# Optimization experiments

Measured on AMD Instinct MI355X. Metric: run time of the kernel, lower is better.

Reference implementation:

```python
import jax, jax.numpy as jnp
from jax import lax
import numpy as np

D_MODEL = 1024
BATCH = 8
SEQ = 2048
DEPTH = 1
DEC_BATCH = 4
DEC_SEQ = 4096

N_META = 16
EPS = 1e-6
D_FF = 2816
SSD_D_INNER = D_MODEL
SSD_HEADDIM = 64
SSD_HEADS = SSD_D_INNER // SSD_HEADDIM
SSD_GROUPS = 4
SSD_STATE = 128
SSD_CONV = 5
SSD_CHUNK = 128
SSD_GN = SSD_GROUPS * SSD_STATE
SSD_CONV_DIM = SSD_D_INNER + 2 * SSD_GN
HG_WIDTH = D_MODEL
HG_HEADDIM = 128
HG_HEADS = HG_WIDTH // HG_HEADDIM
HG_CHUNK = 64
IN_WIDTHS = (SSD_D_INNER, SSD_CONV_DIM, 2 * SSD_HEADS, HG_WIDTH, 2 * HG_WIDTH, HG_WIDTH, HG_WIDTH, 2 * D_MODEL)
IN_COLS = sum(IN_WIDTHS)


def _split_points(widths):
    pts, acc = [], 0
    for w in widths[:-1]:
        acc += w
        pts.append(acc)
    return pts


def rmsnorm(x, w):
    xf = x.astype(jnp.float32)
    y = xf * lax.rsqrt(jnp.mean(xf * xf, axis=-1, keepdims=True) + EPS)
    return (y * w.astype(jnp.float32)).astype(x.dtype)


def swiglu(h, w_gate_up, w_down):
    g, u = jnp.split(h @ w_gate_up, 2, axis=-1)
    return (jax.nn.silu(g) * u) @ w_down


def _pad_front(u, n):
    return jnp.pad(u, [(0, 0), (n, 0)] + [(0, 0)] * (u.ndim - 2))


def _flip(u):
    return jnp.flip(u, axis=1)


def depthwise_conv_centred(u, w, bias):
    c = u.shape[-1]
    y = lax.conv_general_dilated(u, w.reshape(SSD_CONV, 1, c), window_strides=(1,),
                                 padding=[(SSD_CONV // 2, SSD_CONV // 2)],
                                 dimension_numbers=('NWC', 'WIO', 'NWC'), feature_group_count=c)
    return y + bias


def ssd_chunked(x, dt, A, Bm, Cm):
    b, T, H, P = x.shape
    G, N = Bm.shape[2], Bm.shape[3]
    Hg = H // G
    Q = SSD_CHUNK
    c = T // Q
    acs = jnp.cumsum((dt * A).reshape(b, c, Q, G, Hg), axis=2)
    xdt = (x * dt[..., None]).reshape(b, c, Q, G, Hg, P)
    Bc = Bm.reshape(b, c, Q, G, N)
    Cc = Cm.reshape(b, c, Q, G, N)
    mask = jnp.tril(jnp.ones((Q, Q), dtype=bool))[:, :, None, None]
    seg = acs[:, :, :, None] - acs[:, :, None, :]
    Lm = jnp.exp(jnp.where(mask, seg, -jnp.inf))
    CB = jnp.einsum('bctgn,bcsgn->bctsg', Cc, Bc)
    y_diag = jnp.einsum('bctsg,bctsgh,bcsghp->bctghp', CB, Lm, xdt)
    decay_to_end = jnp.exp(acs[:, :, -1:] - acs)
    states = jnp.einsum('bcsgn,bcsgh,bcsghp->bcghpn', Bc, decay_to_end, xdt)
    chunk_decay = jnp.exp(acs[:, :, -1])

    def step(h, inp):
        st, dec = inp
        return dec[..., None, None] * h + st, h

    h0 = jnp.zeros((b, G, Hg, P, N), x.dtype)
    _, prev = lax.scan(step, h0, (jnp.moveaxis(states, 1, 0), jnp.moveaxis(chunk_decay, 1, 0)))
    prev = jnp.moveaxis(prev, 0, 1)
    y_off = jnp.einsum('bctgn,bcghpn,bctgh->bctghp', Cc, prev, jnp.exp(acs))
    return (y_diag + y_off).reshape(b, T, H, P)


def hgrn2_chunked(q, k, v, logf):
    b, T, H, K = q.shape
    V = v.shape[-1]
    Q = HG_CHUNK
    c = T // Q
    q = q.reshape(b, c, Q, H, K)
    k = k.reshape(b, c, Q, H, K)
    v = v.reshape(b, c, Q, H, V)
    bcs = jnp.cumsum(logf.reshape(b, c, Q, H, K), axis=2)
    ref = bcs[:, :, Q // 2:Q // 2 + 1]
    qe = q * jnp.exp(bcs - ref)
    ke = k * jnp.exp(ref - bcs)
    mask = jnp.tril(jnp.ones((Q, Q), dtype=bool))
    A = jnp.where(mask, jnp.einsum('bcthk,bcshk->bchts', qe, ke), 0.0)
    o_intra = jnp.einsum('bchts,bcshv->bcthv', A, v)
    kv = jnp.einsum('bcshk,bcshv->bchkv', k * jnp.exp(bcs[:, :, -1:] - bcs), v)
    chunk_decay = jnp.exp(bcs[:, :, -1])

    def step(S, inp):
        upd, dec = inp
        return dec[..., None] * S + upd, S

    S0 = jnp.zeros((b, H, K, V), q.dtype)
    _, prev = lax.scan(step, S0, (jnp.moveaxis(kv, 1, 0), jnp.moveaxis(chunk_decay, 1, 0)))
    prev = jnp.moveaxis(prev, 0, 1)
    o_inter = jnp.einsum('bcthk,bchkv->bcthv', q * jnp.exp(bcs), prev)
    return (o_intra + o_inter).reshape(b, T, H, V)


def ssd_branch(z, xbc, dt_raw, conv_w, conv_b, dt_bias, a_log, d_skip, norm_w):
    f32 = jnp.float32
    b, L, _ = xbc.shape
    xbc = jax.nn.silu(depthwise_conv_centred(xbc.astype(f32), conv_w.astype(f32), conv_b.astype(f32)))
    xs = xbc[..., :SSD_D_INNER].reshape(b, L, SSD_HEADS, SSD_HEADDIM)
    Bm = xbc[..., SSD_D_INNER:SSD_D_INNER + SSD_GN].reshape(b, L, SSD_GROUPS, SSD_STATE)
    Cm = xbc[..., SSD_D_INNER + SSD_GN:].reshape(b, L, SSD_GROUPS, SSD_STATE)
    dt = jax.nn.softplus(dt_raw.astype(f32).reshape(b, L, 2, SSD_HEADS) + dt_bias.astype(f32))
    A = -jnp.exp(a_log.astype(f32))
    npad = SSD_CHUNK - N_META
    xp, Bp, Cp, dtp = (_pad_front(u, npad) for u in (xs, Bm, Cm, dt))
    y_fwd = ssd_chunked(xp, dtp[:, :, 0], A[0], Bp, Cp)
    y_bwd = _flip(ssd_chunked(_flip(xp), _flip(dtp[:, :, 1]), A[1], _flip(Bp), _flip(Cp)))
    y = (y_fwd + y_bwd)[:, npad:] + d_skip.astype(f32)[:, None] * xs
    y = y.reshape(b, L, SSD_D_INNER) * jax.nn.silu(z.astype(f32))
    return rmsnorm(y, norm_w)


def hgrn2_branch(hq, hf, hi, hg, lb, norm_w):
    f32 = jnp.float32
    b, L, _ = hq.shape
    q = jax.nn.silu(hq.astype(f32)).reshape(b, L, HG_HEADS, HG_HEADDIM)
    v = hi.astype(f32).reshape(b, L, HG_HEADS, HG_HEADDIM)
    lbf = lb.astype(f32).reshape(2, HG_HEADS, HG_HEADDIM)
    f = lbf + (1.0 - lbf) * jax.nn.sigmoid(hf.astype(f32).reshape(b, L, 2, HG_HEADS, HG_HEADDIM))
    k = 1.0 - f
    logf = jnp.log(f)
    npad = HG_CHUNK - N_META
    qp, vp, kp, lfp = (_pad_front(u, npad) for u in (q, v, k, logf))
    o_fwd = hgrn2_chunked(qp, kp[:, :, 0], vp, lfp[:, :, 0])
    o_bwd = _flip(hgrn2_chunked(_flip(qp), _flip(kp[:, :, 1]), _flip(vp), _flip(lfp[:, :, 1])))
    o = (o_fwd + o_bwd)[:, npad:]
    o = o * lax.rsqrt(jnp.mean(o * o, axis=-1, keepdims=True) + EPS) * norm_w.astype(f32).reshape(HG_HEADS, HG_HEADDIM)
    return o.reshape(b, L, HG_WIDTH) * jax.nn.silu(hg.astype(f32))


def hybrid_mixer(h, w_in, conv_w, conv_b, dt_bias, a_log, d_skip, ssd_norm, ssd_w_proj,
                 lb, hg_norm, hg_w_proj, w_out):
    proj = h @ w_in
    z, xbc, dt_raw, hq, hf, hi, hg, gates = jnp.split(proj, _split_points(IN_WIDTHS), axis=-1)
    branch_a = ssd_branch(z, xbc, dt_raw, conv_w, conv_b, dt_bias, a_log, d_skip, ssd_norm) @ ssd_w_proj
    branch_b = hgrn2_branch(hq, hf, hi, hg, lb, hg_norm) @ hg_w_proj
    ga, gb = jnp.split(jax.nn.sigmoid(gates.astype(jnp.float32)), 2, axis=-1)
    merged = ga * branch_a + gb * branch_b
    return (merged @ w_out).astype(h.dtype)


def encoder_trunk(x, meta_tokens, ffn1_norm, ffn1_w_gate_up, ffn1_w_down, mix_norm, w_in,
                  ssd_conv_w, ssd_conv_b, ssd_dt_bias, ssd_a_log, ssd_d, ssd_norm, ssd_w_proj,
                  hg_lb_table, hg_norm, hg_w_proj, w_out, ffn2_norm, ffn2_w_gate_up, ffn2_w_down,
                  final_norm):
    b = x.shape[0]
    meta = jnp.broadcast_to(meta_tokens[None].astype(x.dtype), (b, N_META, x.shape[-1]))
    h = jnp.concatenate([meta, x], axis=1)
    lb_all = jnp.cumsum(jax.nn.softmax(hg_lb_table.astype(jnp.float32), axis=1), axis=1)
    for l in range(DEPTH):
        h = h + 0.5 * swiglu(rmsnorm(h, ffn1_norm[l]), ffn1_w_gate_up[l], ffn1_w_down[l])
        h = h + hybrid_mixer(rmsnorm(h, mix_norm[l]), w_in[l], ssd_conv_w[l], ssd_conv_b[l],
                             ssd_dt_bias[l], ssd_a_log[l], ssd_d[l], ssd_norm[l], ssd_w_proj[l],
                             lb_all[:, l], hg_norm[l], hg_w_proj[l], w_out[l])
        h = h + 0.5 * swiglu(rmsnorm(h, ffn2_norm[l]), ffn2_w_gate_up[l], ffn2_w_down[l])
    return rmsnorm(h, final_norm)[:, N_META:]


def setup_inputs(seed: int = 0) -> dict:
    key = jax.random.key(seed)
    ks = jax.random.split(key, 26)
    nrm = lambda k, shape, scale: jax.random.normal(k, shape, jnp.float32) * scale
    gain = lambda k, shape: 1.0 + 0.05 * jax.random.normal(k, shape, jnp.float32)
    dt0 = jnp.exp(jax.random.uniform(ks[0], (DEPTH, 2, SSD_HEADS), jnp.float32, np.log(1e-3), np.log(1e-1)))
    return {
        'x_prompt': nrm(ks[1], (BATCH, SEQ, D_MODEL), 1.0),
        'x_sample': nrm(ks[2], (DEC_BATCH, DEC_SEQ, D_MODEL), 1.0),
        'meta_tokens': nrm(ks[3], (N_META, D_MODEL), 1.0),
        'ffn1_norm': gain(ks[4], (DEPTH, D_MODEL)),
        'ffn1_w_gate_up': nrm(ks[5], (DEPTH, D_MODEL, 2 * D_FF), D_MODEL ** -0.5),
        'ffn1_w_down': nrm(ks[6], (DEPTH, D_FF, D_MODEL), D_FF ** -0.5),
        'mix_norm': gain(ks[7], (DEPTH, D_MODEL)),
        'w_in': nrm(ks[8], (DEPTH, D_MODEL, IN_COLS), D_MODEL ** -0.5),
        'ssd_conv_w': nrm(ks[9], (DEPTH, SSD_CONV, SSD_CONV_DIM), SSD_CONV ** -0.5),
        'ssd_conv_b': nrm(ks[10], (DEPTH, SSD_CONV_DIM), 0.02),
        'ssd_dt_bias': dt0 + jnp.log(-jnp.expm1(-dt0)),
        'ssd_a_log': jnp.log(jax.random.uniform(ks[11], (DEPTH, 2, SSD_HEADS), jnp.float32, 1.0, 16.0)),
        'ssd_d': gain(ks[12], (DEPTH, SSD_HEADS)),
# ... rest of the reference not shown
```

## Files before the change

kernel.hip:

```cpp
#include <hip/hip_runtime.h>
#include <hip/hip_cooperative_groups.h>
#include <cstdio>
#include <cstdint>
namespace cg = cooperative_groups;

#ifndef STAGE
#define STAGE 99
#endif

#define LAS __attribute__((address_space(3)))
typedef unsigned short bf16_t;
typedef short bf16x8 __attribute__((ext_vector_type(8)));
typedef float f32x4 __attribute__((ext_vector_type(4)));
typedef unsigned u32x4 __attribute__((ext_vector_type(4)));

constexpr int DM = 1024, DFF = 2816, NTOK = 32768, NP_ROWS = 16384;
constexpr int GROUP_ROWS = 8192, NGROUPS = 4;
constexpr float EPS = 1e-6f;
constexpr int IN_COLS = 10272;
constexpr int NPRE = 6144, NPOST = 4096;

constexpr size_t MiB = 1u << 20;
constexpr size_t WS_SS0 = 0, WS_SS1 = 128 * 1024, WS_SS2 = 256 * 1024, WS_SS3 = 384 * 1024, WS_SSM0 = 512 * 1024, WS_SSM1 = 512 * 1024 + 256, WS_LBV = 520 * 1024;
constexpr size_t WS_BAR = 640 * 1024;
// ... 200 lines not shown
                for (int n = 0; n < 2; ++n)
#pragma unroll
                    for (int i = 0; i < 4; ++i) { const float g = acc[ai][0][m][n][i] * s, up = acc[ai][1][m][n][i] * s; o[4 * n + i] = fsilu(g) * up; }
                *(u32x4*)dst = pack8(o);
            }
    }
};

template <int RES  , int OUT  >
struct EpiRes {
    static constexpr bool PERM = true;
    const float* xp; const float* xs; bf16_t* hb; float* outf; float alpha; float* ss_out; int row_base;
    __device__ __forceinline__ void operator()(const Acc& acc, const Unit& u, int wr, int wc, int fr, int fq) const {
        const int row0 = row_base + u.pm * BM + wr * 64 + fr, col0 = u.pn * BM + wc * 32 + 8 * fq;
#pragma unroll
        for (int ai = 0; ai < 2; ++ai)
#pragma unroll
            for (int m = 0; m < 4; ++m) {
                const int r = row0 + ai * HALF + m * 16; float sq = 0.f;
#pragma unroll
                for (int bj = 0; bj < 2; ++bj) {
                    const int c = col0 + bj * HALF; float res[8], v[8];
                    if (RES == 0) { const float* xr = (r < NP_ROWS ? xp + (size_t)r * DM : xs + (size_t)(r - NP_ROWS) * DM) + c; const f32x4 a = *(const f32x4*)xr, b = *(const f32x4*)(xr + 4);
                        res[0] = a[0]; res[1] = a[1]; res[2] = a[2]; res[3] = a[3]; res[4] = b[0]; res[5] = b[1]; res[6] = b[2]; res[7] = b[3]; }
                    else { const u32x4 w = *(const u32x4*)(hb + (size_t)r * DM + c); unpack8(w, res); }
#pragma unroll
                    for (int n = 0; n < 2; ++n)
#pragma unroll
                        for (int i = 0; i < 4; ++i) { const float t = res[4 * n + i] + alpha * acc[ai][bj][m][n][i]; v[4 * n + i] = t; sq += t * t; }
                    if (OUT == 0) *(u32x4*)(hb + (size_t)r * DM + c) = pack8(v);
                    else { float* o = outf + (size_t)r * DM + c; *(f32x4*)o = (f32x4){v[0], v[1], v[2], v[3]}; *(f32x4*)(o + 4) = (f32x4){v[4], v[5], v[6], v[7]}; }
                }
                sq += __shfl_xor(sq, 16); sq += __shfl_xor(sq, 32);
                if (fq == 0) atomicAdd(ss_out + r, sq);
            }
    }
};

struct EpiPre {
    static constexpr bool PERM = true;
    bf16_t* xbc; bf16_t* q; bf16_t* logf; bf16_t* v; const float* ss; const float* lbv; int grow0;
    __device__ __forceinline__ void operator()(const Acc& acc, const Unit& u, int wr, int wc, int fr, int fq) const {
        const int row0 = u.pm * BM + wr * 64 + fr, pn = u.pn;
        int mode, ld, cb; bf16_t* base;
        if (pn < 8) { mode = 0; base = xbc; ld = 2048; cb = pn * 256; }
        else if (pn < 12) { mode = 1; base = q; ld = 1024; cb = (pn - 8) * 256; }
        else if (pn < 20) { mode = 2; base = logf; ld = 2048; cb = (pn - 12) * 256; }
        else { mode = 0; base = v; ld = 1024; cb = (pn - 20) * 256; }
        const int col0 = cb + wc * 32 + 8 * fq;
#pragma unroll
        for (int ai = 0; ai < 2; ++ai)
#pragma unroll
            for (int m = 0; m < 4; ++m) {
                const int r = row0 + ai * HALF + m * 16;
                const float s = __builtin_amdgcn_rsqf(ss[grow0 + r] * (1.f / DM) + EPS);
#pragma unroll
                for (int bj = 0; bj < 2; ++bj) {
                    const int c = col0 + bj * HALF; float o[8];
#pragma unroll
                    for (int n = 0; n < 2; ++n)
#pragma unroll
                        for (int i = 0; i < 4; ++i) o[4 * n + i] = acc[ai][bj][m][n][i] * s;
                    u32x4 w;
                    if (mode == 0) w = pack8(o);
                    else if (mode == 1) {
#pragma unroll
                        for (int i = 0; i < 8; ++i) o[i] = fsilu(o[i]);
                        w = pack8(o);
                    } else {
                        const f32x4 l0 = *(const f32x4*)(lbv + c), l1 = *(const f32x4*)(lbv + c + 4);
                        const float lb[8] = {l0[0], l0[1], l0[2], l0[3], l1[0], l1[1], l1[2], l1[3]};
#pragma unroll
                        for (int i = 0; i < 8; ++i) { const float f = lb[i] + (1.f - lb[i]) * fsigmoid(o[i]); o[i] = __logf(f); }
                        w.x = pkh2(o[0], o[1]); w.y = pkh2(o[2], o[3]); w.z = pkh2(o[4], o[5]); w.w = pkh2(o[6], o[7]);
                    }
                    *(u32x4*)(base + (size_t)r * ld + c) = w;
                }
            }
    }
};

struct EpiPost {
    static constexpr bool PERM = true;
    bf16_t* zg; bf16_t* gates; const float* ss; int grow0;
    __device__ __forceinline__ void operator()(const Acc& acc, const Unit& u, int wr, int wc, int fr, int fq) const {
        const int row0 = u.pm * BM + wr * 64 + fr, pn = u.pn;
        const bool isg = pn >= 8; bf16_t* base = isg ? gates : zg; const int col0 = (isg ? pn - 8 : pn) * 256 + wc * 32 + 8 * fq;
#pragma unroll
        for (int ai = 0; ai < 2; ++ai)
#pragma unroll
            for (int m = 0; m < 4; ++m) {
                const int r = row0 + ai * HALF + m * 16;
                const float s = __builtin_amdgcn_rsqf(ss[grow0 + r] * (1.f / DM) + EPS);
#pragma unroll
                for (int bj = 0; bj < 2; ++bj) {
                    const int c = col0 + bj * HALF; float o[8];
#pragma unroll
                    for (int n = 0; n < 2; ++n)
#pragma unroll
                        for (int i = 0; i < 4; ++i) { const float t = acc[ai][bj][m][n][i] * s; o[4 * n + i] = isg ? fsigmoid(t) : fsilu(t); }
                    *(u32x4*)(base + (size_t)r * 2048 + c) = pack8(o);
                }
            }
    }
};

template <int FIRST>
struct EpiMerge {
    static constexpr bool PERM = true;
    bf16_t* merged; const bf16_t* gates;
    __device__ __forceinline__ void operator()(const Acc& acc, const Unit& u, int wr, int wc, int fr, int fq) const {
        const int row0 = u.pm * BM + wr * 64 + fr, col0 = u.pn * BM + wc * 32 + 8 * fq;
#pragma unroll
        for (int ai = 0; ai < 2; ++ai)
#pragma unroll
            for (int m = 0; m < 4; ++m) {
                const int r = row0 + ai * HALF + m * 16;
#pragma unroll
                for (int bj = 0; bj < 2; ++bj) {
                    const int c = col0 + bj * HALF; float gt[8], o[8];
                    unpack8(*(const u32x4*)(gates + (size_t)r * 2048 + (FIRST ? 0 : 1024) + c), gt);
                    if (FIRST) {
#pragma unroll
                        for (int i = 0; i < 8; ++i) o[i] = 0.f;
                    } else unpack8(*(const u32x4*)(merged + (size_t)r * DM + c), o);
#pragma unroll
                    for (int n = 0; n < 2; ++n)
#pragma unroll
                        for (int i = 0; i < 4; ++i) o[4 * n + i] += gt[4 * n + i] * acc[ai][bj][m][n][i];
                    *(u32x4*)(merged + (size_t)r * DM + c) = pack8(o);
                }
            }
    }
};
}

__device__ __forceinline__ f32x4 sg16(const bf16_t* A, int lda, const bf16_t* Bt, int K, int lane) {
    const int r = lane & 15, q = lane >> 4;
    const bf16_t* ap = A + (size_t)r * lda + q * 8; const bf16_t* bp = Bt + (size_t)r * K + q * 8;
    f32x4 acc = {0.f, 0.f, 0.f, 0.f};
    for (int k = 0; k < K; k += 256) {
        bf16x8 a[8], b[8];
#pragma unroll
        for (int u = 0; u < 8; ++u) { a[u] = *(const bf16x8*)(ap + k + 32 * u); b[u] = *(const bf16x8*)(bp + k + 32 * u); }
#pragma unroll
        for (int u = 0; u < 8; ++u) acc = __builtin_amdgcn_mfma_f32_16x16x32_bf16(a[u], b[u], acc, 0, 0, 0);
    }
    return acc;
}

__device__ __forceinline__ void tr_item(const float* W, int N, int K, int n0, int k0, bf16_t* WT, int drow, const float* scale, LAS float* scr, int lane) {
#pragma unroll 8
    for (int i = 0; i < 32; ++i) { const int kk = 2 * i + (lane >> 5); float v = W[(size_t)(k0 + kk) * N + n0 + (lane & 31)]; if (scale) v *= scale[k0 + kk]; scr[kk * 33 + (lane & 31)] = v; }
    asm volatile("s_waitcnt lgkmcnt(0)" ::: "memory");
    const int c = lane & 7;
#pragma unroll
    for (int j = 0; j < 4; ++j) { const int n = (lane >> 3) + 8 * j; const LAS float* s = scr + (8 * c) * 33 + n;
        u32x4 o; o.x = pk2(s[0 * 33], s[1 * 33]); o.y = pk2(s[2 * 33], s[3 * 33]); o.z = pk2(s[4 * 33], s[5 * 33]); o.w = pk2(s[6 * 33], s[7 * 33]);
        *(u32x4*)(WT + (size_t)(drow + n) * K + k0 + 8 * c) = o; }
    asm volatile("s_waitcnt lgkmcnt(0)" ::: "memory");
}
__device__ __forceinline__ void tr_job(const float* W, int N, int K, int c0, int nc, bf16_t* WT, int d0, int mode, const float* scale, LAS float* scr, int gw, int ngw, int lane) {
    const int nblk = nc / 32, nitems = (K / 64) * nblk;
    for (int it = gw; it < nitems; it += ngw) {
        const int kb = it / nblk, nb = it % nblk, n0 = 32 * nb; int drow;
        if (mode == 0) drow = d0 + n0;
        else { const int j = n0 < DFF ? n0 : n0 - DFF; drow = (j / 128) * 256 + (j % 128) + (n0 < DFF ? 0 : 128); }
        tr_item(W, N, K, c0 + n0, 64 * kb, WT, drow, scale, scr, lane);
    }
}

constexpr int B_X1 = 0, B_X2 = 17408, B_VA = 35840, B_VB = 46080, B_ACS = 56320, B_R = 56576, B_C1 = 56832, B_C2 = 57344, B_E = 57856, BUFSZ = 58368;
constexpr int L_M = 2 * BUFSZ, L_S = L_M + 9216, L_OUT = L_S + 17408, SCAN_LDS_END = L_OUT + 9216;
constexpr int P136 = 136, P144 = 144, P80 = 80, P72 = 72;
typedef short v4i16_t __attribute__((ext_vector_type(4)));

#define LDF(base, row, col, pitch) (*(const LAS bf16x8*)(lds + (base) + ((row) * (pitch) + (col)) * 2))
__device__ __forceinline__ bf16x8 trfrag(LAS unsigned char* lds, int base, int pitch, int c, int ks, int lane) {
    const int g = lane >> 4, q = (lane & 15) >> 2, p = lane & 3;
    const int off = base + ((32 * ks + 8 * g + q) * pitch + 16 * c + 4 * p) * 2;
    const v4i16_t v0 = __builtin_amdgcn_ds_read_tr16_b64_v4i16((LAS v4i16_t*)(lds + off));
    const v4i16_t v1 = __builtin_amdgcn_ds_read_tr16_b64_v4i16((LAS v4i16_t*)(lds + off + 8 * pitch));
    return __builtin_shufflevector(v0, v1, 0, 1, 2, 3, 4, 5, 6, 7);
}

struct ScanItem {
    int kind;
    int head, dir, vh, nC;
    int row0;
    int grow0;
    const bf16_t* xc; const bf16_t* xcm; const float* dt; const float* dtm; float Aneg;
    const bf16_t* q; const bf16_t* logf; const bf16_t* v; const bf16_t* logfm; const bf16_t* vm; const float* hsc;
    bf16_t* out;
    int ocol;
};
// ... 187 lines not shown
        unsigned nloc = b.st[0], nx = b.st[1];
        if (nloc == 0u) { xcd_barrier_complete(bar, b.x, nloc, nx); b.st[0] = nloc; b.st[1] = nx; }
        const unsigned old = xb_add(&bar[XB_XSUB(b.x)], 1u);
        const unsigned gen = old / nloc;
        if (old + 1u == (gen + 1u) * nloc) {
            __builtin_amdgcn_fence(__ATOMIC_RELEASE, "agent");
            asm volatile("s_waitcnt vmcnt(0)" ::: "memory");
            const unsigned og = xb_add(&bar[XB_TOP], 1u);
            const unsigned tg = og / nx;
            if (og + 1u == (tg + 1u) * nx) xb_add(&bar[XB_TOPGEN], 1u);
            else XB_SPIN(xb_ld(&bar[XB_TOPGEN]) == tg, bar);
            __builtin_amdgcn_fence(__ATOMIC_ACQUIRE, "agent");
            xb_add(&bar[XB_XGEN(b.x)], 1u);
            asm volatile("s_waitcnt vmcnt(0)" ::: "memory");
        } else {
            XB_SPIN(xb_ld(&bar[XB_XGEN(b.x)]) == gen, bar);
            __builtin_amdgcn_fence(__ATOMIC_ACQUIRE, "agent");
            asm volatile("s_waitcnt vmcnt(0)" ::: "memory");
        }
    }
    __syncthreads();
}

struct Params { const float* in[23]; float* out; unsigned char* ws; };

constexpr int LDS_BST = 152576;
constexpr int LDS_BYTES = 152832;

__global__ void __launch_bounds__(512, 2) fwd_mega(Params P) {
    extern __shared__ __attribute__((aligned(16))) unsigned char lds_raw[];
    LAS unsigned char* lds = (LAS unsigned char*)lds_raw;
    cg::grid_group grid = cg::this_grid();
    const int G = gridDim.x, bx = blockIdx.x;
#define WSD unsigned char* ws = P.ws; asm volatile("" : "+s"(ws)); unsigned char* dob = (unsigned char*)P.out; asm volatile("" : "+s"(dob)); (void)dob
    volatile LAS unsigned* bst = (volatile LAS unsigned*)(lds + LDS_BST);
    if (threadIdx.x < 2) bst[threadIdx.x] = 0u;
    __syncthreads();
    (void)xcd_barrier_post((unsigned*)(P.ws + WS_BAR), bst);
#define GSYNC do { XcdBarrier _xb; _xb.bar = (unsigned*)(P.ws + WS_BAR); _xb.x = xb_xcc_id(); _xb.st = (volatile LAS unsigned*)(lds + LDS_BST); xcd_barrier(_xb); } while (0)
#define IDS WSD; const int tid = fresh_tid(), lane = tid & 63, wave = __builtin_amdgcn_readfirstlane(tid >> 6), gw = bx * 8 + wave, NGW = G * 8, gt = bx * 512 + tid, NGT = G * 512; (void)lane; (void)gw; (void)NGW; (void)gt; (void)NGT
#define x_p (P.in[0])
#define x_s (P.in[1])
#define meta (P.in[2])
#define SS0 ((float*)(ws + WS_SS0))
#define SS1 ((float*)(ws + WS_SS1))
#define SS2 ((float*)(ws + WS_SS2))
#define SS3 ((float*)(ws + WS_SS3))
#define SSM0 ((float*)(ws + WS_SSM0))
#define SSM1 ((float*)(ws + WS_SSM1))
#define LBV ((float*)(ws + WS_LBV))
#define HBM ((bf16_t*)(ws + M_HBM))
#define ACTM ((bf16_t*)(ws + M_ACTM))
#define XBCM ((bf16_t*)(ws + M_XBCM))
#define QM ((bf16_t*)(ws + M_QM))
#define LOGFM ((bf16_t*)(ws + M_LOGFM))
#define VM ((bf16_t*)(ws + M_VM))
#define DTM ((float*)(ws + M_DTM))
#define XCM ((bf16_t*)(ws + M_XCM))
#define DT ((float*)(ws + WS_DT))
#define WGU1 ((bf16_t*)(ws + WS_WGU1))
#define WD1 ((bf16_t*)(ws + WS_WD1))
#define WGU2 ((bf16_t*)(ws + WS_WGU2))
#define WD2 ((bf16_t*)(ws + WS_WD2))
#define WPRE ((bf16_t*)(ws + WS_WPRE))
#define WPOST ((bf16_t*)(ws + WS_WPOST))
#define WA ((bf16_t*)(ws + WS_WA))
#define WB ((bf16_t*)(ws + WS_WB))
#define WOUT ((bf16_t*)(ws + WS_WOUT))
#define WDT ((bf16_t*)(ws + WS_WDT))
#define HB ((bf16_t*)(ws + WS_HB))
#define ACT0 ((bf16_t*)(ws + WS_F))
#define ACT1 ((bf16_t*)dob)
#define QB ((bf16_t*)(ws + WS_QB))
#define VB ((bf16_t*)(ws + WS_VB))
#define ZG ((bf16_t*)(ws + WS_ZG))
#define GATES ((bf16_t*)(ws + WS_GATES))
#define SA QB
#define SB VB
#define XBC ((bf16_t*)(dob + DO_Y))
#define YF ((bf16_t*)(dob + DO_Y))
#define YB ((bf16_t*)(dob + DO_Y + 16 * MiB))
#define XC ((bf16_t*)(dob + DO_XC))
#define LOGF ((bf16_t*)(dob + DO_LOGF))
#define MERGED LOGF
#define OF ((bf16_t*)(dob + DO_OF))
#define OB ((bf16_t*)(dob + DO_OB))
#define QE1 ((bf16_t*)(ws + WS_QE1))
#define HSC ((float*)(ws + WS_HSC))

    {
        IDS;
        LAS float* scr = (LAS float*)(lds + wave * 16384);
        tr_job(P.in[4], 2 * DFF, DM, 0, 2 * DFF, WGU1, 0, 1, P.in[3], scr, gw, NGW, lane);
        tr_job(P.in[5], DM, DFF, 0, DM, WD1, 0, 0, nullptr, scr, gw, NGW, lane);
        tr_job(P.in[20], 2 * DFF, DM, 0, 2 * DFF, WGU2, 0, 1, P.in[19], scr, gw, NGW, lane);
        tr_job(P.in[21], DM, DFF, 0, DM, WD2, 0, 0, nullptr, scr, gw, NGW, lane);
        tr_job(P.in[7], IN_COLS, DM, 1024, 2048, WPRE, 0, 0, P.in[6], scr, gw, NGW, lane);
        tr_job(P.in[7], IN_COLS, DM, 3104, 1024, WPRE, 2048, 0, P.in[6], scr, gw, NGW, lane);
        tr_job(P.in[7], IN_COLS, DM, 4128, 2048, WPRE, 3072, 0, P.in[6], scr, gw, NGW, lane);
        tr_job(P.in[7], IN_COLS, DM, 6176, 1024, WPRE, 5120, 0, P.in[6], scr, gw, NGW, lane);
        tr_job(P.in[7], IN_COLS, DM, 3072, 32, WDT, 0, 0, P.in[6], scr, gw, NGW, lane);
        tr_job(P.in[7], IN_COLS, DM, 0, 1024, WPOST, 0, 0, P.in[6], scr, gw, NGW, lane);
        tr_job(P.in[7], IN_COLS, DM, 7200, 1024, WPOST, 1024, 0, P.in[6], scr, gw, NGW, lane);
        tr_job(P.in[7], IN_COLS, DM, 8224, 2048, WPOST, 2048, 0, P.in[6], scr, gw, NGW, lane);
        tr_job(P.in[14], DM, DM, 0, DM, WA, 0, 0, P.in[13], scr, gw, NGW, lane);
        tr_job(P.in[17], DM, DM, 0, DM, WB, 0, 0, P.in[16], scr, gw, NGW, lane);
        tr_job(P.in[18], DM, DM, 0, DM, WOUT, 0, 0, nullptr, scr, gw, NGW, lane);
        for (int r = gw; r < NTOK + 16; r += NGW) {
            const bool ism = r >= NTOK; const int rr = ism ? r - NTOK : r;
            const float* xr = ism ? meta + (size_t)rr * DM : (rr < NP_ROWS ? x_p + (size_t)rr * DM : x_s + (size_t)(rr - NP_ROWS) * DM);
            bf16_t* orow = ism ? HBM + (size_t)rr * DM : HB + (size_t)rr * DM;
            float s = 0.f;
#pragma unroll
            for (int j = 0; j < 4; ++j) { const f32x4 v = *(const f32x4*)(xr + 4 * lane + 256 * j); s += (v[0] * v[0] + v[1] * v[1]) + (v[2] * v[2] + v[3] * v[3]);
                *(unsigned long long*)(orow + 4 * lane + 256 * j) = (unsigned long long)pk2(v[0], v[1]) | ((unsigned long long)pk2(v[2], v[3]) << 32); }
            s = wave_sum(s);
            if (lane == 0) { if (ism) SSM0[rr] = s; else SS0[rr] = s; }
        }
        for (int i = gt; i < NTOK; i += NGT) { SS1[i] = 0.f; SS2[i] = 0.f; SS3[i] = 0.f; }
        if (gt < 16) SSM1[gt] = 0.f;
        for (int i = gt; i < 2048; i += NGT) { const int d = i >> 10, w = i & 1023; const float* t = P.in[15]; LBV[i] = fsigmoid(t[d * 2048 + w] - t[d * 2048 + 1024 + w]); }
    }
    grid.sync();

    {
        IDS;
        if (gw < 176) {
            const int j0 = 16 * gw, brow = (j0 / 128) * 256 + (j0 % 128);
            const f32x4 ag = sg16(HBM, DM, WGU1 + (size_t)brow * DM, DM, lane), au = sg16(HBM, DM, WGU1 + (size_t)(brow + 128) * DM, DM, lane);
#pragma unroll
            for (int j = 0; j < 4; ++j) { const int row = 4 * (lane >> 4) + j; const float s = __builtin_amdgcn_rsqf(SSM0[row] * (1.f / DM) + EPS);
                ACTM[(size_t)row * DFF + j0 + (lane & 15)] = (bf16_t)f2bf(fsilu(ag[j] * s) * (au[j] * s)); }
        }
        pg8::Gemm g{HB, WGU1, NTOK, 2 * DFF, DM}; pg8::StaticOrder S; S.init(NTOK, 2 * DFF, G, bx);
        pg8::EpiGU E{ACT0, ACT1, NP_ROWS, SS0, 0};
        pg8::gemm_phase<pg8::EpiGU, pg8::StaticOrder, true, true>(lds, g, S, E);
    }
    GSYNC;
    {
        IDS;
        if (gw < 64) {
            const f32x4 a = sg16(ACTM, DFF, WD1 + (size_t)(16 * gw) * DFF, DFF, lane);
#pragma unroll
            for (int j = 0; j < 4; ++j) { const int row = 4 * (lane >> 4) + j, col = 16 * gw + (lane & 15); const float v = meta[(size_t)row * DM + col] + 0.5f * a[j];
                HBM[(size_t)row * DM + col] = (bf16_t)f2bf(v); float sq = v * v; sq += __shfl_xor(sq, 1); sq += __shfl_xor(sq, 2); sq += __shfl_xor(sq, 4); sq += __shfl_xor(sq, 8);
                if ((lane & 15) == 0) atomicAdd(SSM1 + row, sq); }
        }
#pragma unroll 1
        for (int h = 0; h < 2; ++h) {
            pg8::Gemm g{h ? ACT1 : ACT0, WD1, NP_ROWS, DM, DFF}; pg8::StaticOrder S; S.init(NP_ROWS, DM, G, bx);
            pg8::EpiRes<0, 0> E{x_p, x_s, HB, nullptr, 0.5f, SS1, h * NP_ROWS};
            pg8::gemm_phase<pg8::EpiRes<0, 0>, pg8::StaticOrder, true, true>(lds, g, S, E);
        }
    }
    GSYNC;

#if STAGE >= 2
#pragma unroll 1
    for (int grp = 0; grp < NGROUPS; ++grp) {
        const int grow0 = grp * GROUP_ROWS;
        const int nseq = grp < 2 ? 4 : 2, SL = grp < 2 ? 2048 : 4096;
        {
            IDS;
            if (grp == 0) {
                for (int t = gw; t < 384 + 2; t += NGW) {
                    if (t < 384) {
                        const int c0 = 16 * t; const f32x4 a = sg16(HBM, DM, WPRE + (size_t)c0 * DM, DM, lane);
// ... 31 lines not shown
            if (((pass ^ (wave >> 2)) & 1) == 0) {
            for (int task = gt; task < (GROUP_ROWS / 16) * 256; task += NGT) {
                const int cgp = task & 255, rb = task >> 8, c = 8 * cgp, t0 = 16 * rb, seq0 = (t0 / SL) * SL, tl0 = t0 - seq0;
                float w[5][8], bias[8];
#pragma unroll
                for (int j = 0; j < 5; ++j) { const f32x4 a = *(const f32x4*)(cw + j * 2048 + c), b = *(const f32x4*)(cw + j * 2048 + c + 4); w[j][0] = a[0]; w[j][1] = a[1]; w[j][2] = a[2]; w[j][3] = a[3]; w[j][4] = b[0]; w[j][5] = b[1]; w[j][6] = b[2]; w[j][7] = b[3]; }
                { const f32x4 a = *(const f32x4*)(cb + c), b = *(const f32x4*)(cb + c + 4); bias[0] = a[0]; bias[1] = a[1]; bias[2] = a[2]; bias[3] = a[3]; bias[4] = b[0]; bias[5] = b[1]; bias[6] = b[2]; bias[7] = b[3]; }
                float win[5][8];
#define CONV_LD(dst, tau) do { const int _t = (tau); u32x4 _w = {0u, 0u, 0u, 0u}; \
                    if (_t < 0) _w = *(const u32x4*)(XBCM + (size_t)(16 + _t) * 2048 + c); else if (_t < SL) _w = *(const u32x4*)(XBC + (size_t)(seq0 + _t) * 2048 + c); \
                    unpack8(_w, dst); } while (0)
                CONV_LD(win[0], tl0 - 2); CONV_LD(win[1], tl0 - 1); CONV_LD(win[2], tl0); CONV_LD(win[3], tl0 + 1);
#pragma unroll
                for (int i = 0; i < 16; ++i) {
                    CONV_LD(win[4], tl0 + i + 2);
                    float o[8];
#pragma unroll
                    for (int e = 0; e < 8; ++e) { float a = bias[e];
#pragma unroll
                        for (int j = 0; j < 5; ++j) a += w[j][e] * win[j][e];
                        o[e] = fsilu(a); }
                    *(u32x4*)(XC + (size_t)(t0 + i) * 2048 + c) = pack8(o);
#pragma unroll
                    for (int j = 0; j < 4; ++j)
#pragma unroll
                        for (int e = 0; e < 8; ++e) win[j][e] = win[j + 1][e];
                }
            }
            for (int task = gt; task < nseq * 16 * 256; task += NGT) {
                const int cgp = task & 255, m = (task >> 8) & 15, sq = task >> 12, c = 8 * cgp, seq0 = sq * SL;
                const int sg = grp < 2 ? grp * 4 + sq : 8 + (grp - 2) * 2 + sq;
                float a[8];
                { const f32x4 b0 = *(const f32x4*)(cb + c), b1 = *(const f32x4*)(cb + c + 4); a[0] = b0[0]; a[1] = b0[1]; a[2] = b0[2]; a[3] = b0[3]; a[4] = b1[0]; a[5] = b1[1]; a[6] = b1[2]; a[7] = b1[3]; }
#pragma unroll
                for (int j = 0; j < 5; ++j) { const int mm = m + j - 2; if (mm < 0) continue;
                    const u32x4 wv_ = mm < 16 ? *(const u32x4*)(XBCM + (size_t)mm * 2048 + c) : *(const u32x4*)(XBC + (size_t)(seq0 + mm - 16) * 2048 + c);
                    float xv[8]; unpack8(wv_, xv); const f32x4 w0 = *(const f32x4*)(cw + j * 2048 + c), w1 = *(const f32x4*)(cw + j * 2048 + c + 4);
                    a[0] += w0[0] * xv[0]; a[1] += w0[1] * xv[1]; a[2] += w0[2] * xv[2]; a[3] += w0[3] * xv[3]; a[4] += w1[0] * xv[4]; a[5] += w1[1] * xv[5]; a[6] += w1[2] * xv[6]; a[7] += w1[3] * xv[7]; }
#pragma unroll
                for (int e = 0; e < 8; ++e) a[e] = fsilu(a[e]);
                *(u32x4*)(XCM + ((size_t)sg * 16 + m) * 2048 + c) = pack8(a);
            }
            } else {
            for (int unit = gw; unit < (GROUP_ROWS / 64) * 128; unit += NGW) {
                const int j = unit & 127, ch = unit >> 7; const size_t row = (size_t)ch * 64 + lane;
                const u32x4 qw = *(const u32x4*)(QB + row * 1024 + 8 * j), l0 = *(const u32x4*)(LOGF + row * 2048 + 8 * j), l1 = *(const u32x4*)(LOGF + row * 2048 + 1024 + 8 * j);
                float qv[8], x0[8], x1[8], qe0[8], ke0[8], qe1[8], ke1[8]; unpack8(qw, qv);
                x0[0] = hlo(l0.x); x0[1] = hhi(l0.x); x0[2] = hlo(l0.y); x0[3] = hhi(l0.y); x0[4] = hlo(l0.z); x0[5] = hhi(l0.z); x0[6] = hlo(l0.w); x0[7] = hhi(l0.w);
                x1[0] = hlo(l1.x); x1[1] = hhi(l1.x); x1[2] = hlo(l1.y); x1[3] = hhi(l1.y); x1[4] = hlo(l1.z); x1[5] = hhi(l1.z); x1[6] = hlo(l1.w); x1[7] = hhi(l1.w);
                float* hs = HSC + (size_t)ch * 6144 + 8 * j; float t0s = 0.f, r0s = 0.f, t1s = 0.f, r1s = 0.f;
#pragma unroll
                for (int e = 0; e < 8; ++e) {
                    const float p0 = wave_scan(x0[e], lane), tot0 = lane_bcast(p0, 63), ref0 = lane_bcast(p0, 31);
                    qe0[e] = qv[e] * __expf(p0 - ref0); ke0[e] = (1.f - __expf(x0[e])) * __expf(ref0 - p0);
                    const float p1 = wave_scan(x1[e], lane), tot1 = lane_bcast(p1, 63), b1 = tot1 - p1 + x1[e], ref1 = lane_bcast(b1, 32);
                    qe1[e] = qv[e] * __expf(b1 - ref1); ke1[e] = (1.f - __expf(x1[e])) * __expf(ref1 - b1);
                    if (lane == e) { t0s = tot0; r0s = ref0; t1s = tot1; r1s = ref1; }
                }
                if (lane < 8) { hs[lane] = __expf(t0s); hs[2048 + lane] = __expf(t0s - r0s); hs[4096 + lane] = __expf(r0s);
                                hs[1024 + lane] = __expf(t1s); hs[2048 + 1024 + lane] = __expf(t1s - r1s); hs[4096 + 1024 + lane] = __expf(r1s); }
                *(u32x4*)(QB + row * 1024 + 8 * j) = pack8(qe0); *(u32x4*)(QE1 + row * 1024 + 8 * j) = pack8(qe1);
                *(u32x4*)(LOGF + row * 2048 + 8 * j) = pack8(ke0); *(u32x4*)(LOGF + row * 2048 + 1024 + 8 * j) = pack8(ke1);
            }
            }
            }
#undef CONV_LD
        }
        GSYNC;
        {
            WSD;
            const int nitems = nseq * 64;
#pragma unroll 1
            for (int item = bx; item < nitems; item += G) {
                ScanItem it; const int half = nseq * 32; it.kind = item / half; const int rem = item % half, sq = rem / 32, r2 = rem % 32;
                const int sg = grp < 2 ? grp * 4 + sq : 8 + (grp - 2) * 2 + sq;
                it.nC = SL / 64; it.row0 = sq * SL; it.grow0 = grow0 + sq * SL;
                it.xc = XC; it.xcm = XCM + (size_t)sg * 16 * 2048; it.dt = DT; it.dtm = DTM; it.q = QB; it.logf = LOGF; it.v = VB; it.logfm = LOGFM; it.vm = VM;
                if (it.kind == 0) { it.head = r2 >> 1; it.dir = r2 & 1; it.vh = 0; it.Aneg = -__expf(P.in[11][it.dir * 16 + it.head]); it.out = it.dir ? YB : YF; it.ocol = it.head * 64;
                    it.dtm = DTM + it.dir * 16; scan_run<0>(lds, it); }
                else { it.head = r2 >> 2; it.dir = (r2 >> 1) & 1; it.vh = r2 & 1; it.Aneg = 0.f; it.out = it.dir ? OB : OF; it.ocol = it.head * 128 + it.vh * 64;
                    it.logfm = LOGFM + it.dir * 1024; it.q = it.dir ? QE1 : QB; it.hsc = HSC; scan_run<1>(lds, it); }
            }
            const int gp = nitems >= G ? G : G - nitems, cp = nitems >= G ? bx : bx - nitems;
            pg8::Gemm g{HB + (size_t)grow0 * DM, WPOST, GROUP_ROWS, NPOST, DM}; pg8::StaticOrder S; S.init(GROUP_ROWS, NPOST, gp, cp);
            pg8::EpiPost E{ZG, GATES, SS1, grow0};
            pg8::gemm_phase<pg8::EpiPost, pg8::StaticOrder, true, true>(lds, g, S, E);
        }
        GSYNC;
        {
            IDS;
            const float* dsk = P.in[12];
            for (int r = gw; r < GROUP_ROWS; r += NGW) {
                float ya[2][8], oa[2][8]; float ssq = 0.f;
#pragma unroll
                for (int j = 0; j < 2; ++j) { const int c = 8 * lane + 512 * j; float yf[8], yb[8], xs[8], zz[8];
                    unpack8(*(const u32x4*)(YF + (size_t)r * 1024 + c), yf); unpack8(*(const u32x4*)(YB + (size_t)r * 1024 + c), yb);
                    unpack8(*(const u32x4*)(XC + (size_t)r * 2048 + c), xs); unpack8(*(const u32x4*)(ZG + (size_t)r * 2048 + c), zz);
                    const float dk = dsk[c >> 6];
#pragma unroll
                    for (int e = 0; e < 8; ++e) { const float v = (yf[e] + yb[e] + dk * xs[e]) * zz[e]; ya[j][e] = v; ssq += v * v; } }
                ssq = wave_sum(ssq); const float rstd = __builtin_amdgcn_rsqf(ssq * (1.f / DM) + EPS);
#pragma unroll
                for (int j = 0; j < 2; ++j) { const int c = 8 * lane + 512 * j; float of[8], ob[8], hg[8]; float hs = 0.f;
                    unpack8(*(const u32x4*)(OF + (size_t)r * 1024 + c), of); unpack8(*(const u32x4*)(OB + (size_t)r * 1024 + c), ob); unpack8(*(const u32x4*)(ZG + (size_t)r * 2048 + 1024 + c), hg);
#pragma unroll
                    for (int e = 0; e < 8; ++e) { const float v = of[e] + ob[e]; oa[j][e] = v; hs += v * v; }
                    hs += __shfl_xor(hs, 1); hs += __shfl_xor(hs, 2); hs += __shfl_xor(hs, 4); hs += __shfl_xor(hs, 8);
                    const float hr = __builtin_amdgcn_rsqf(hs * (1.f / 128.f) + EPS);
#pragma unroll
                    for (int e = 0; e < 8; ++e) oa[j][e] = oa[j][e] * hr * hg[e]; }
#pragma unroll
                for (int j = 0; j < 2; ++j) { const int c = 8 * lane + 512 * j;
#pragma unroll
                    for (int e = 0; e < 8; ++e) ya[j][e] *= rstd;
                    *(u32x4*)(SA + (size_t)r * 1024 + c) = pack8(ya[j]); *(u32x4*)(SB + (size_t)r * 1024 + c) = pack8(oa[j]); }
            }
        }
        GSYNC;
        {
            WSD;
            { pg8::Gemm g{SA, WA, GROUP_ROWS, DM, DM}; pg8::StaticOrder S; S.init(GROUP_ROWS, DM, G, bx); pg8::EpiMerge<1> E{MERGED, GATES};
              pg8::gemm_phase<pg8::EpiMerge<1>, pg8::StaticOrder, true, true>(lds, g, S, E); }
            { pg8::Gemm g{SB, WB, GROUP_ROWS, DM, DM}; pg8::StaticOrder S; S.init(GROUP_ROWS, DM, G, bx); pg8::EpiMerge<0> E{MERGED, GATES};
              pg8::gemm_phase<pg8::EpiMerge<0>, pg8::StaticOrder, true, true>(lds, g, S, E); }
        }
        GSYNC;
        {
            WSD;
            pg8::Gemm g{MERGED, WOUT, GROUP_ROWS, DM, DM}; pg8::StaticOrder S; S.init(GROUP_ROWS, DM, G, bx);
            pg8::EpiRes<1, 0> E{nullptr, nullptr, HB, nullptr, 1.0f, SS2, grow0};
            pg8::gemm_phase<pg8::EpiRes<1, 0>, pg8::StaticOrder, true, true>(lds, g, S, E);
        }
        GSYNC;
    }
#define SSF SS2
#else
#define SSF SS1
#endif

#pragma unroll 1
    for (int h = 0; h < 2; ++h) {
        {
            WSD;
            pg8::Gemm g{HB + (size_t)h * NP_ROWS * DM, WGU2, NP_ROWS, 2 * DFF, DM}; pg8::StaticOrder S; S.init(NP_ROWS, 2 * DFF, G, bx);
            pg8::EpiGU E{ACT0, ACT0, NP_ROWS, SSF, h * NP_ROWS};
            pg8::gemm_phase<pg8::EpiGU, pg8::StaticOrder, true, true>(lds, g, S, E);
        }
        GSYNC;
        {
            WSD;
            pg8::Gemm g{ACT0, WD2, NP_ROWS, DM, DFF}; pg8::StaticOrder S; S.init(NP_ROWS, DM, G, bx);
            pg8::EpiRes<1, 1> E{nullptr, nullptr, HB, P.out, 0.5f, SS3, h * NP_ROWS};
            pg8::gemm_phase<pg8::EpiRes<1, 1>, pg8::StaticOrder, true, true>(lds, g, S, E);
        }
        GSYNC;
    }
    {
        IDS;
        const float* fw = P.in[22];
        for (int r = gw; r < NTOK; r += NGW) {
            const float rstd = __builtin_amdgcn_rsqf(SS3[r] * (1.f / DM) + EPS); float* o = P.out + (size_t)r * DM;
#pragma unroll
            for (int j = 0; j < 4; ++j) { const int c = 4 * lane + 256 * j; f32x4 v = *(const f32x4*)(o + c); const f32x4 w = *(const f32x4*)(fw + c);
                v[0] *= rstd * w[0]; v[1] *= rstd * w[1]; v[2] *= rstd * w[2]; v[3] *= rstd * w[3]; *(f32x4*)(o + c) = v; }
        }
    }
}

extern "C" void kernel_launch(void* const* d_in, const int* in_sizes, int n_in, void* d_out, int out_size, void* d_ws, size_t ws_size, hipStream_t stream) {
    static int grid = 0;
    if (grid == 0) {
        if (n_in != 23 || out_size != NTOK * DM || ws_size < WS_END) { fprintf(stderr, "kernel_launch: unexpected shapes (n_in %d out %d ws %zu)\n", n_in, out_size, ws_size); grid = -1; return; }
        int dev = 0, cus = 0, per_cu = 0;
        hipGetDevice(&dev); hipDeviceGetAttribute(&cus, hipDeviceAttributeMultiprocessorCount, dev);
        hipFuncSetAttribute((const void*)fwd_mega, hipFuncAttributeMaxDynamicSharedMemorySize, LDS_BYTES);
        hipOccupancyMaxActiveBlocksPerMultiprocessor(&per_cu, (const void*)fwd_mega, 512, LDS_BYTES);
        if (per_cu < 1) { fprintf(stderr, "kernel_launch: occupancy query says %d blocks per CU\n", per_cu); grid = -1; return; }
        grid = cus;
    }
    if (grid < 0) return;
    Params p{};
    for (int i = 0; i < 23; ++i) p.in[i] = (const float*)d_in[i];
    p.out = (float*)d_out; p.ws = (unsigned char*)d_ws;
    (void)hipMemsetAsync((unsigned char*)d_ws + WS_BAR, 0, 16384, stream);
    void* args[] = {&p};
    hipError_t e = hipLaunchCooperativeKernel((const void*)fwd_mega, dim3(grid), dim3(512), args, LDS_BYTES, stream);
    if (e != hipSuccess) fprintf(stderr, "cooperative launch failed: %s (grid %d)\n", hipGetErrorString(e), grid);
}
```

Baseline: 3.562 ms.

## Batch mixer gate/merge/output GEMMs across pairs of row groups

The gate half of the post-scan projection, the two merge GEMMs and the output projection now run once for every two row groups, over 16384 rows, instead of once per 8192-row group. Even groups park their SA/SB operands in the gate buffer, and odd groups process both. The goal is to cut the number of grid-wide syncs and improve GEMM tile utilisation by giving each phase more work. The cost is extra buffer aliasing (gates and merged output move to new offsets) and a larger memory footprint, which could cause overlap hazards.

```diff
diff --git a/kernel.hip b/kernel.hip
--- a/kernel.hip
+++ b/kernel.hip
@@ -306,10 +306,9 @@
 
 struct EpiPost {
     static constexpr bool PERM = true;
-    bf16_t* zg; bf16_t* gates; const float* ss; int grow0;
+    bf16_t* out; const float* ss; int grow0; int gmode;
     __device__ __forceinline__ void operator()(const Acc& acc, const Unit& u, int wr, int wc, int fr, int fq) const {
-        const int row0 = u.pm * BM + wr * 64 + fr, pn = u.pn;
-        const bool isg = pn >= 8; bf16_t* base = isg ? gates : zg; const int col0 = (isg ? pn - 8 : pn) * 256 + wc * 32 + 8 * fq;
+        const int row0 = u.pm * BM + wr * 64 + fr, col0 = u.pn * 256 + wc * 32 + 8 * fq;
 #pragma unroll
         for (int ai = 0; ai < 2; ++ai)
 #pragma unroll
@@ -322,8 +321,8 @@
 #pragma unroll
                     for (int n = 0; n < 2; ++n)
 #pragma unroll
-                        for (int i = 0; i < 4; ++i) { const float t = acc[ai][bj][m][n][i] * s; o[4 * n + i] = isg ? fsigmoid(t) : fsilu(t); }
-                    *(u32x4*)(base + (size_t)r * 2048 + c) = pack8(o);
+                        for (int i = 0; i < 4; ++i) { const float t = acc[ai][bj][m][n][i] * s; o[4 * n + i] = gmode ? fsigmoid(t) : fsilu(t); }
+                    *(u32x4*)(out + (size_t)r * 2048 + c) = pack8(o);
                 }
             }
     }
@@ -332,9 +331,9 @@
 template <int FIRST>
 struct EpiMerge {
     static constexpr bool PERM = true;
-    bf16_t* merged; const bf16_t* gates;
+    bf16_t* merged; const bf16_t* gates; int rbase;
     __device__ __forceinline__ void operator()(const Acc& acc, const Unit& u, int wr, int wc, int fr, int fq) const {
-        const int row0 = u.pm * BM + wr * 64 + fr, col0 = u.pn * BM + wc * 32 + 8 * fq;
+        const int row0 = rbase + u.pm * BM + wr * 64 + fr, col0 = u.pn * BM + wc * 32 + 8 * fq;
 #pragma unroll
         for (int ai = 0; ai < 2; ++ai)
 #pragma unroll
@@ -688,7 +687,9 @@
 #define YB ((bf16_t*)(dob + DO_Y + 16 * MiB))
 #define XC ((bf16_t*)(dob + DO_XC))
 #define LOGF ((bf16_t*)(dob + DO_LOGF))
-#define MERGED LOGF
+#define PARK GATES
+#define GATES2 ((bf16_t*)(dob))
+#define MERGED2 ((bf16_t*)(dob + 64 * MiB))
 #define OF ((bf16_t*)(dob + DO_OF))
 #define OB ((bf16_t*)(dob + DO_OB))
 #define QE1 ((bf16_t*)(ws + WS_QE1))
@@ -886,14 +887,15 @@
                     it.logfm = LOGFM + it.dir * 1024; it.q = it.dir ? QE1 : QB; it.hsc = HSC; scan_run<1>(lds, it); }
             }
             const int gp = nitems >= G ? G : G - nitems, cp = nitems >= G ? bx : bx - nitems;
-            pg8::Gemm g{HB + (size_t)grow0 * DM, WPOST, GROUP_ROWS, NPOST, DM}; pg8::StaticOrder S; S.init(GROUP_ROWS, NPOST, gp, cp);
-            pg8::EpiPost E{ZG, GATES, SS1, grow0};
+            pg8::Gemm g{HB + (size_t)grow0 * DM, WPOST, GROUP_ROWS, NPOST / 2, DM}; pg8::StaticOrder S; S.init(GROUP_ROWS, NPOST / 2, gp, cp);
+            pg8::EpiPost E{ZG, SS1, grow0, 0};
             pg8::gemm_phase<pg8::EpiPost, pg8::StaticOrder, true, true>(lds, g, S, E);
         }
         GSYNC;
         {
             IDS;
             const float* dsk = P.in[12];
+            bf16_t* const sa = (grp & 1) ? SA : PARK; bf16_t* const sb = (grp & 1) ? SB : PARK + (size_t)GROUP_ROWS * DM;
             for (int r = gw; r < GROUP_ROWS; r += NGW) {
                 float ya[2][8], oa[2][8]; float ssq = 0.f;
 #pragma unroll
@@ -917,25 +919,39 @@
                 for (int j = 0; j < 2; ++j) { const int c = 8 * lane + 512 * j;
 #pragma unroll
                     for (int e = 0; e < 8; ++e) ya[j][e] *= rstd;
-                    *(u32x4*)(SA + (size_t)r * 1024 + c) = pack8(ya[j]); *(u32x4*)(SB + (size_t)r * 1024 + c) = pack8(oa[j]); }
+                    *(u32x4*)(sa + (size_t)r * 1024 + c) = pack8(ya[j]); *(u32x4*)(sb + (size_t)r * 1024 + c) = pack8(oa[j]); }
             }
         }
         GSYNC;
-        {
-            WSD;
-            { pg8::Gemm g{SA, WA, GROUP_ROWS, DM, DM}; pg8::StaticOrder S; S.init(GROUP_ROWS, DM, G, bx); pg8::EpiMerge<1> E{MERGED, GATES};
-              pg8::gemm_phase<pg8::EpiMerge<1>, pg8::StaticOrder, true, true>(lds, g, S, E); }
-            { pg8::Gemm g{SB, WB, GROUP_ROWS, DM, DM}; pg8::StaticOrder S; S.init(GROUP_ROWS, DM, G, bx); pg8::EpiMerge<0> E{MERGED, GATES};
-              pg8::gemm_phase<pg8::EpiMerge<0>, pg8::StaticOrder, true, true>(lds, g, S, E); }
-        }
-        GSYNC;
-        {
-            WSD;
-            pg8::Gemm g{MERGED, WOUT, GROUP_ROWS, DM, DM}; pg8::StaticOrder S; S.init(GROUP_ROWS, DM, G, bx);
-            pg8::EpiRes<1, 0> E{nullptr, nullptr, HB, nullptr, 1.0f, SS2, grow0};
-            pg8::gemm_phase<pg8::EpiRes<1, 0>, pg8::StaticOrder, true, true>(lds, g, S, E);
-        }
-        GSYNC;
+        if (grp & 1) {
+            const int prow0 = (grp - 1) * GROUP_ROWS;
+            {
+                WSD;
+                pg8::Gemm g{HB + (size_t)prow0 * DM, WPOST + (size_t)(NPOST / 2) * DM, 2 * GROUP_ROWS, NPOST / 2, DM}; pg8::StaticOrder S; S.init(2 * GROUP_ROWS, NPOST / 2, G, bx);
+                pg8::EpiPost E{GATES2, SS1, prow0, 1};
+                pg8::gemm_phase<pg8::EpiPost, pg8::StaticOrder, true, true>(lds, g, S, E);
+            }
+            GSYNC;
+            {
+                WSD;
+#pragma unroll 1
+                for (int gi = 0; gi < 2; ++gi) {
+                    const bf16_t* sa = gi ? SA : PARK; const bf16_t* sb = gi ? SB : PARK + (size_t)GROUP_ROWS * DM; const int c = (bx + gi * (G / 2)) % G;
+                    { pg8::Gemm g{sa, WA, GROUP_ROWS, DM, DM}; pg8::StaticOrder S; S.init(GROUP_ROWS, DM, G, c); pg8::EpiMerge<1> E{MERGED2, GATES2, gi * GROUP_ROWS};
+                      pg8::gemm_phase<pg8::EpiMerge<1>, pg8::StaticOrder, true, true>(lds, g, S, E); }
+                    { pg8::Gemm g{sb, WB, GROUP_ROWS, DM, DM}; pg8::StaticOrder S; S.init(GROUP_ROWS, DM, G, c); pg8::EpiMerge<0> E{MERGED2, GATES2, gi * GROUP_ROWS};
+                      pg8::gemm_phase<pg8::EpiMerge<0>, pg8::StaticOrder, true, true>(lds, g, S, E); }
+                }
+            }
+            GSYNC;
+            {
+                WSD;
+                pg8::Gemm g{MERGED2, WOUT, 2 * GROUP_ROWS, DM, DM}; pg8::StaticOrder S; S.init(2 * GROUP_ROWS, DM, G, bx);
+                pg8::EpiRes<1, 0> E{nullptr, nullptr, HB, nullptr, 1.0f, SS2, prow0};
+                pg8::gemm_phase<pg8::EpiRes<1, 0>, pg8::StaticOrder, true, true>(lds, g, S, E);
+            }
+            GSYNC;
+        }
     }
 #define SSF SS2
 #else
```

Result: faster. 3.459 ms (-2.9%).
